# Kernel optimization log

Hardware: AMD Instinct MI355X
Metric: run time of the kernel (lower is better)

The kernel has to match this reference:

```python
"""Two layers of a hybrid causal decoder trunk: parallel short gated convolution and sliding-window GQA with sinks, gated merge, squared-ReLU MLP, sandwich RMSNorm, adaLN conditioning and a shared T5 relative-position bias. One inference step serves a prompt group and a sample group with the same weights.

Inputs:
  x_prompt (BATCH, SEQ, D_MODEL), x_sample (DEC_BATCH, DEC_SEQ, D_MODEL)
  c_prompt (BATCH, D_MODEL), c_sample (DEC_BATCH, D_MODEL)
  state_conv (DEPTH, DEC_BATCH, CONV_WIDTH-1, CONV_DIM): last 2 conv-input rows
  cache_k, cache_v (DEPTH, DEC_BATCH, min(WINDOW, PAST_LEN), N_KV_HEADS, HEAD_DIM): window buffers, oldest first (positions PAST_LEN-128 .. PAST_LEN-1)
  per-layer weights stacked on a leading DEPTH axis, and rel_table (N_BUCKETS, N_HEADS) shared by all layers.
Outputs (tuple):
  y_prompt (BATCH, SEQ, D_MODEL)
  y_sample (DEC_BATCH, DEC_SEQ, D_MODEL)
  conv_prompt (DEPTH, BATCH, CONV_WIDTH-1, CONV_DIM)
  k_prompt, v_prompt (DEPTH, BATCH, min(WINDOW, SEQ), N_KV_HEADS, HEAD_DIM)
  conv_sample (DEPTH, DEC_BATCH, CONV_WIDTH-1, CONV_DIM)
  k_sample, v_sample (DEPTH, DEC_BATCH, min(WINDOW, PAST_LEN), N_KV_HEADS, HEAD_DIM)
"""
import math
import jax, jax.numpy as jnp
from jax import lax

D_MODEL = 1024
BATCH = 4
SEQ = 4096
DEPTH = 2
DEC_BATCH = 128
DEC_SEQ = 8
PAST_LEN = 8192

N_HEADS = 16
N_KV_HEADS = 2
HEAD_DIM = 64
GROUP = N_HEADS // N_KV_HEADS
ATTN_WIDTH = N_HEADS * HEAD_DIM
KV_WIDTH = N_KV_HEADS * HEAD_DIM
CONV_DIM = D_MODEL
CONV_WIDTH = 3
WINDOW = 128
BLOCK = 128
N_BUCKETS = 32
MAX_DISTANCE = 128
D_FF = 4 * D_MODEL
N_BRANCH = 2
N_MOD = 6
RMS_EPS = 1e-6
NEG_INF = -1e30
PROJ_COLS = 3 * CONV_DIM + ATTN_WIDTH + 2 * KV_WIDTH + N_BRANCH * D_MODEL
SPLITS = (CONV_DIM, 2 * CONV_DIM, 3 * CONV_DIM, 3 * CONV_DIM + ATTN_WIDTH,
          3 * CONV_DIM + ATTN_WIDTH + KV_WIDTH, 3 * CONV_DIM + ATTN_WIDTH + 2 * KV_WIDTH)


def rms_norm(x, g):
    xf = x.astype(jnp.float32)
    y = xf * lax.rsqrt(jnp.mean(xf * xf, axis=-1, keepdims=True) + RMS_EPS)
    return (y * g.astype(jnp.float32)).astype(x.dtype)


def rel_bucket(dist):
    n = jnp.maximum(dist, 0)
    max_exact = N_BUCKETS // 2
    nf = jnp.maximum(n, 1).astype(jnp.float32)
    large = max_exact + (jnp.log(nf / max_exact) / math.log(MAX_DISTANCE / max_exact)
                         * (N_BUCKETS - max_exact)).astype(jnp.int32)
    large = jnp.minimum(large, N_BUCKETS - 1)
    return jnp.where(n < max_exact, n, large)


def window_attention(q, k, v, dist, key_ok, rel_table, sinks):
    n, lq = q.shape[:2]
    lk = k.shape[1]
    qg = q.reshape(n, lq, N_KV_HEADS, GROUP, HEAD_DIM)
    s = jnp.einsum('nqkgd,nskd->nkgqs', qg, k, preferred_element_type=jnp.float32) * (HEAD_DIM ** -0.5)
    bias = rel_table[rel_bucket(dist)].astype(jnp.float32)
    bias = jnp.transpose(bias, (2, 0, 1)).reshape(N_KV_HEADS, GROUP, lq, lk)
    valid = (dist >= 0) & (dist < WINDOW)
    mask = valid[None] & key_ok[:, None, :]
    s = jnp.where(mask[:, None, None], s + bias, NEG_INF)
    sink = jnp.broadcast_to(sinks.astype(jnp.float32).reshape(1, N_KV_HEADS, GROUP, 1, 1),
                            s.shape[:-1] + (1,))
    p = jax.nn.softmax(jnp.concatenate([s, sink], axis=-1), axis=-1)[..., :-1]
    o = jnp.einsum('nkgqs,nskd->nqkgd', p.astype(v.dtype), v)
    return o.reshape(n, lq, ATTN_WIDTH)


def prompt_attention(q, k, v, rel_table, sinks):
    b, s = q.shape[:2]
    nb = s // BLOCK
    qb = q.reshape(b * nb, BLOCK, N_HEADS, HEAD_DIM)

    def band(t):
        tb = t.reshape(b, nb, BLOCK, N_KV_HEADS, HEAD_DIM)
        prev = jnp.pad(tb, ((0, 0), (1, 0), (0, 0), (0, 0), (0, 0)))[:, :-1]
        return jnp.concatenate([prev, tb], axis=2).reshape(b * nb, 2 * BLOCK, N_KV_HEADS, HEAD_DIM)

    dist = (jnp.arange(BLOCK)[:, None] + BLOCK) - jnp.arange(2 * BLOCK)[None, :]
    key_ok = (jnp.arange(nb)[:, None] > 0) | (jnp.arange(2 * BLOCK)[None, :] >= BLOCK)
    key_ok = jnp.tile(key_ok, (b, 1))
    o = window_attention(qb, band(k), band(v), dist, key_ok, rel_table, sinks)
    w = min(WINDOW, s)
    return o.reshape(b, s, ATTN_WIDTH), k[:, -w:], v[:, -w:]


def sample_attention(q, k, v, k_buf, v_buf, rel_table, sinks):
    buf = k_buf.shape[1]
    t = q.shape[1]
    kk = jnp.concatenate([k_buf, k.astype(k_buf.dtype)], axis=1)
    vv = jnp.concatenate([v_buf, v.astype(v_buf.dtype)], axis=1)
    q_pos = buf + jnp.arange(t)
    k_pos = jnp.arange(buf + t)
    dist = q_pos[:, None] - k_pos[None, :]
    key_ok = jnp.ones((1, buf + t), dtype=bool)
    o = window_attention(q, kk, vv, dist, key_ok, rel_table, sinks)
    return o, kk[:, -buf:], vv[:, -buf:]


def short_conv(u, prefix, conv_w):
    ext = jnp.concatenate([prefix.astype(u.dtype), u], axis=1)
    L = u.shape[1]
    y = conv_w[0] * ext[:, 0:L]
    for j in range(1, CONV_WIDTH):
        y = y + conv_w[j] * ext[:, j:j + L]
    return y, ext[:, -(CONV_WIDTH - 1):]


def trunk_layer(x, c, conv_prefix, attn_fn, w_ada, b_ada, g_pre1, w_in, conv_w, w_br_conv,
                w_br_attn, w_o, sinks, g_post1, g_pre2, w_ff1, w_ff2, g_post2, rel_table):
    n, L = x.shape[:2]
    mod = jnp.einsum('bd,de->be', jax.nn.silu(c), w_ada) + b_ada
    sh1, sc1, ga1, sh2, sc2, ga2 = [m[:, None, :] for m in jnp.split(mod, N_MOD, axis=-1)]
    h = rms_norm(x, g_pre1) * (1 + sc1) + sh1
    proj = jnp.einsum('bld,de->ble', h, w_in)
    b_g, c_g, xc, q, k, v, gates = jnp.split(proj, SPLITS, axis=-1)
    conv_out, conv_tail = short_conv(c_g * xc, conv_prefix, conv_w)
    y_conv = jnp.einsum('blc,cd->bld', b_g * conv_out, w_br_conv)
    attn_out, k_tail, v_tail = attn_fn(q.reshape(n, L, N_HEADS, HEAD_DIM),
                                       k.reshape(n, L, N_KV_HEADS, HEAD_DIM),
                                       v.reshape(n, L, N_KV_HEADS, HEAD_DIM), rel_table, sinks)
    y_attn = jnp.einsum('bla,ad->bld', attn_out, w_br_attn)
    g_conv, g_attn = jnp.split(jax.nn.sigmoid(gates), N_BRANCH, axis=-1)
    mixed = jnp.einsum('bld,de->ble', g_conv * y_conv + g_attn * y_attn, w_o)
    x = x + ga1 * rms_norm(mixed, g_post1)
    h2 = rms_norm(x, g_pre2) * (1 + sc2) + sh2
    ff = jnp.einsum('blf,fd->bld', jnp.square(jax.nn.relu(jnp.einsum('bld,df->blf', h2, w_ff1))), w_ff2)
    x = x + ga2 * rms_norm(ff, g_post2)
    return x, conv_tail, k_tail, v_tail


def setup_inputs(seed: int = 0) -> dict:
    key = jax.random.key(seed)
    ks = jax.random.split(key, 26)

    def nrm(k, shape, scale):
        return jax.random.normal(k, shape, jnp.float32) * scale

    buf = min(WINDOW, PAST_LEN)
    return {
        "x_prompt": nrm(ks[0], (BATCH, SEQ, D_MODEL), 1.0),
        "x_sample": nrm(ks[1], (DEC_BATCH, DEC_SEQ, D_MODEL), 1.0),
        "c_prompt": nrm(ks[2], (BATCH, D_MODEL), 1.0),
        "c_sample": nrm(ks[3], (DEC_BATCH, D_MODEL), 1.0),
        "state_conv": nrm(ks[4], (DEPTH, DEC_BATCH, CONV_WIDTH - 1, CONV_DIM), 1.0),
        "cache_k": nrm(ks[5], (DEPTH, DEC_BATCH, buf, N_KV_HEADS, HEAD_DIM), 1.0),
        "cache_v": nrm(ks[6], (DEPTH, DEC_BATCH, buf, N_KV_HEADS, HEAD_DIM), 1.0),
        "w_ada": nrm(ks[7], (DEPTH, D_MODEL, N_MOD * D_MODEL), 0.3 * D_MODEL ** -0.5),
        "b_ada": nrm(ks[8], (DEPTH, N_MOD * D_MODEL), 0.02),
        "g_pre1": 1.0 + nrm(ks[9], (DEPTH, D_MODEL), 0.05),
        "w_in": nrm(ks[10], (DEPTH, D_MODEL, PROJ_COLS), D_MODEL ** -0.5),
        "conv_w": nrm(ks[11], (DEPTH, CONV_WIDTH, CONV_DIM), CONV_WIDTH ** -0.5),
        "w_br_conv": nrm(ks[12], (DEPTH, CONV_DIM, D_MODEL), CONV_DIM ** -0.5),
        "w_br_attn": nrm(ks[13], (DEPTH, ATTN_WIDTH, D_MODEL), ATTN_WIDTH ** -0.5),
        "w_o": nrm(ks[14], (DEPTH, D_MODEL, D_MODEL), D_MODEL ** -0.5),
        "sinks": nrm(ks[15], (DEPTH, N_HEADS), 0.5),
        "g_post1": 1.0 + nrm(ks[16], (DEPTH, D_MODEL), 0.05),
        "g_pre2": 1.0 + nrm(ks[17], (DEPTH, D_MODEL), 0.05),
        "w_ff1": nrm(ks[18], (DEPTH, D_MODEL, D_FF), D_MODEL ** -0.5),
        "w_ff2": nrm(ks[19], (DEPTH, D_FF, D_MODEL), D_FF ** -0.5),
        "g_post2": 1.0 + nrm(ks[20], (DEPTH, D_MODEL), 0.05),
        "rel_table": nrm(ks[21], (N_BUCKETS, N_HEADS), 0.5),
    }


def reference(x_prompt, x_sample, c_prompt, c_sample, state_conv, cache_k, cache_v,
              w_ada, b_ada, g_pre1, w_in, conv_w, w_br_conv, w_br_attn, w_o, sinks,
              g_post1, g_pre2, w_ff1, w_ff2, g_post2, rel_table):
    xp, xs = x_prompt, x_sample
    conv_p, k_p, v_p, conv_s, k_s, v_s = [], [], [], [], [], []
    zero_prefix = jnp.zeros((xp.shape[0], CONV_WIDTH - 1, CONV_DIM), xp.dtype)
    for l in range(DEPTH):
        weights = (w_ada[l], b_ada[l], g_pre1[l], w_in[l], conv_w[l], w_br_conv[l], w_br_attn[l],
                   w_o[l], sinks[l], g_post1[l], g_pre2[l], w_ff1[l], w_ff2[l], g_post2[l], rel_table)
        xp, ct, kt, vt = trunk_layer(xp, c_prompt, zero_prefix, prompt_attention, *weights)
        conv_p.append(ct); k_p.append(kt); v_p.append(vt)

        def samp_attn(q, k, v, tbl, snk, kb=cache_k[l], vb=cache_v[l]):
            return sample_attention(q, k, v, kb, vb, tbl, snk)

        xs, ct, kt, vt = trunk_layer(xs, c_sample, state_conv[l], samp_attn, *weights)
        conv_s.append(ct); k_s.append(kt); v_s.append(vt)
    conv_prompt = jnp.stack(conv_p)
    k_prompt = jnp.stack(k_p)
    v_prompt = jnp.stack(v_p)
    conv_sample = jnp.stack(conv_s)
    k_sample = jnp.stack(k_s)
    v_sample = jnp.stack(v_s)
    return (xp, xs, conv_prompt, k_prompt, v_prompt, conv_sample, k_sample, v_sample)
```

## Files before the change

### kernel.hip

```cpp
#include <hip/hip_runtime.h>
#include <cstdio>
#include <cstdint>

#define LAS __attribute__((address_space(3)))
#define GAS __attribute__((address_space(1)))
typedef unsigned short bf16_t;
typedef short bf16x8 __attribute__((ext_vector_type(8)));
typedef short s16x4 __attribute__((ext_vector_type(4)));
typedef float f32x2 __attribute__((ext_vector_type(2)));
typedef float f32x4 __attribute__((ext_vector_type(4)));
typedef float f32x16 __attribute__((ext_vector_type(16)));
typedef unsigned u32x2 __attribute__((ext_vector_type(2)));
typedef unsigned u32x4 __attribute__((ext_vector_type(4)));
typedef __bf16 bf16x2_t __attribute__((ext_vector_type(2)));

#ifndef PHMASK
#define PHMASK 1023
#endif
#ifndef MK_PER_PHASE_LAUNCH
#define MK_PER_PHASE_LAUNCH 0
#endif

constexpr int D = 1024, SEQ = 4096, NB = 4, NS = 128, TS = 8, NH = 16, HD = 64, FF = 4096, NMOD = 6;
constexpr int MP = NB * SEQ, MS = NS * TS, M = MP + MS;
// ... 177 lines not shown
            PG8_WAIT_V(8); PG8_WAIT_L(0); PG8_BAR; PG8_MMA(0, 0, At, B0); PG8_MMA(0, 1, At, B1); PG8_BAR; PG8_SCHED;
            PG8_LDA(At, 1, 1); PG8_STAGE(PG8_SB(1, 0), b3, voffB); PG8_STAGE(PG8_SB(1, 1), b3 + hstepB, voffB); PG8_STAGE(PG8_SA(1, 0), a3, voffA);
            PG8_WAIT_V(8); PG8_WAIT_L(0); PG8_BAR; PG8_MMA(1, 0, At, B0); PG8_MMA(1, 1, At, B1); PG8_BAR; PG8_SCHED;
        }
        if (wr == 0) PG8_BAR;
        E(acc, cur, wr, wc, fr, fq);
        if (!has_next) break;
#pragma unroll
        for (int a = 0; a < 2; ++a)
#pragma unroll
            for (int b = 0; b < 2; ++b)
#pragma unroll
                for (int m = 0; m < 4; ++m)
#pragma unroll
                    for (int n = 0; n < 2; ++n) acc[a][b][m][n] = (f32x4){0.f, 0.f, 0.f, 0.f};
        cur = nxt; cA = nA; cB = nB; ++ui;
        if (wr == 1) PG8_BAR;
    }
    PG8_WAIT_V(0);
    PG8_BAR;
#undef PG8_SA
#undef PG8_SB
#undef PG8_STAGE
#undef PG8_LDA
#undef PG8_LDB
#undef PG8_MMA
#undef PG8_WAIT_V
#undef PG8_WAIT_L
#undef PG8_BAR
#undef PG8_SCHED
#undef PG8_PTRS
}
}

constexpr int NWAVES = 8, NTHR = NWAVES * 64;
constexpr int RING_BYTES = 131072, LDSCTL_OFF = RING_BYTES, MISC_OFF = LDSCTL_OFF + 320, LDS_BYTES = 147456;
constexpr int NPHASE = 18;
constexpr int CW_BAR = 4096;

#define RLX_AGENT __ATOMIC_RELAXED, __HIP_MEMORY_SCOPE_AGENT
#define LDS_WAIT() asm volatile("s_waitcnt lgkmcnt(0)" ::: "memory")
__device__ __forceinline__ unsigned f2bf(float f) { unsigned u = __builtin_bit_cast(unsigned, f); return (u + 0x7fffu + ((u >> 16) & 1u)) >> 16; }
__device__ __forceinline__ unsigned pk2(float lo, float hi) { return f2bf(lo) | (f2bf(hi) << 16); }
using pg8::bf_lo; using pg8::bf_hi; using pg8::cvt_pk_bf16;

#define XB_TMO      128
#define XB_XCNT(j)  (256  + 64 * (j))
#define XB_XSUB(j)  (1280 + 64 * (j))
#define XB_XGEN(j)  (2304 + 64 * (j))
#define XB_TOP      3328
#define XB_TOPGEN   3392
#define XCD_BAR_WORDS 3456
#define XB_SPIN_CAP (1u << 18)
__device__ __forceinline__ unsigned xb_ld(unsigned* p)              { return __hip_atomic_load(p, __ATOMIC_RELAXED, __HIP_MEMORY_SCOPE_AGENT); }
__device__ __forceinline__ unsigned xb_add(unsigned* p, unsigned v) { return __hip_atomic_fetch_add(p, v, __ATOMIC_RELAXED, __HIP_MEMORY_SCOPE_AGENT); }
__device__ __forceinline__ unsigned xb_xcc_id() { return (unsigned)__builtin_amdgcn_s_getreg((3 << 11) | 20) & 0xFu; }
#define XB_SPIN(cond, bar) do { unsigned _sp = 0; while (cond) { __builtin_amdgcn_s_sleep(1); \
    if ((++_sp & 255u) == 0u) { if (xb_ld(&(bar)[XB_TMO])) break; if (_sp > XB_SPIN_CAP) { atomicAdd(&(bar)[XB_TMO], 1u); break; } } } } while (0)
struct XcdBarrier { unsigned* bar; unsigned x; volatile LAS unsigned* st; };
__device__ __forceinline__ XcdBarrier xcd_barrier_post(unsigned* bar, volatile LAS unsigned* st) {
    XcdBarrier b; b.bar = bar; b.x = xb_xcc_id(); b.st = st;
    if (threadIdx.x == 0) (void)xb_add(&bar[XB_XCNT(b.x)], 1u);
    return b;
}
__device__ __forceinline__ void xcd_barrier_complete(unsigned* bar, unsigned x, unsigned& nloc, unsigned& nx) {
    const unsigned G = gridDim.x * gridDim.y * gridDim.z;
    unsigned sum, cnt, mine, sp = 0u;
    for (;;) {
        sum = 0u; cnt = 0u; mine = 0u;
#pragma unroll 1
        for (unsigned j = 0; j < 16; ++j) { const unsigned c = xb_ld(&bar[XB_XCNT(j)]); sum += c; cnt += (c > 0u) ? 1u : 0u; mine = (j == x) ? c : mine; }
        if (sum == G) break;
        __builtin_amdgcn_s_sleep(1);
        if ((++sp & 255u) == 0u) { if (xb_ld(&bar[XB_TMO])) break; if (sp > XB_SPIN_CAP) { atomicAdd(&bar[XB_TMO], 1u); break; } }
    }
    nloc = mine > 0u ? mine : 1u; nx = cnt > 0u ? cnt : 1u;
}
__device__ __forceinline__ void xcd_barrier(const XcdBarrier& b) {
    asm volatile("s_waitcnt vmcnt(0)" ::: "memory");
    __syncthreads();
    if (threadIdx.x == 0) {
        unsigned* bar = b.bar;
        __builtin_amdgcn_s_waitcnt(0);
        unsigned nloc = b.st[0], nx = b.st[1];
        if (nloc == 0u) { xcd_barrier_complete(bar, b.x, nloc, nx); b.st[0] = nloc; b.st[1] = nx; }
        const unsigned old = xb_add(&bar[XB_XSUB(b.x)], 1u);
        const unsigned gen = old / nloc;
        if (old + 1u == (gen + 1u) * nloc) {
            __builtin_amdgcn_fence(__ATOMIC_RELEASE, "agent");
            asm volatile("s_waitcnt vmcnt(0)" ::: "memory");
            const unsigned og = xb_add(&bar[XB_TOP], 1u);
            const unsigned tg = og / nx;
            if (og + 1u == (tg + 1u) * nx) xb_add(&bar[XB_TOPGEN], 1u);
            else XB_SPIN(xb_ld(&bar[XB_TOPGEN]) == tg, bar);
            __builtin_amdgcn_fence(__ATOMIC_ACQUIRE, "agent");
            xb_add(&bar[XB_XGEN(b.x)], 1u);
            asm volatile("s_waitcnt vmcnt(0)" ::: "memory");
        } else {
            XB_SPIN(xb_ld(&bar[XB_XGEN(b.x)]) == gen, bar);
            __builtin_amdgcn_fence(__ATOMIC_ACQUIRE, "agent");
            asm volatile("s_waitcnt vmcnt(0)" ::: "memory");
        }
    }
    __syncthreads();
}

struct Args { const float* in[22]; float* out; unsigned char* ws; int ph_lo, ph_hi; };
typedef const __attribute__((address_space(4))) Args* ArgsP;
__device__ __forceinline__ ArgsP args_ptr() { ArgsP p = (ArgsP)__builtin_amdgcn_kernarg_segment_ptr(); asm volatile("" : "+s"(p)); return p; }

__device__ __forceinline__ float wave_sum(float v) {
#pragma unroll
    for (int o = 1; o < 64; o <<= 1) v += __shfl_xor(v, o);
    return v;
}

__device__ __forceinline__ int win_dst_row(int c) {
    if (c >= 1024 && c < 3072) { const int x = c >= 2048, ch = c - 1024 - 1024 * x; return 1024 + 256 * (ch >> 7) + 128 * x + (ch & 127); }
    return c;
}
__device__ __forceinline__ void transpose_item(const float* W, int K, int N, bf16_t* WT, int row_off, bool perm_in, LAS float* scr, int item, int lane) {
    const int nblk = N / 32, kb = item / nblk, nb = item % nblk, k0 = 64 * kb, n0 = 32 * nb;
#pragma unroll 8
    for (int i = 0; i < 32; ++i) { const int kk = 2 * i + (lane >> 5); scr[kk * 33 + (lane & 31)] = W[(size_t)(k0 + kk) * N + n0 + (lane & 31)]; }
    LDS_WAIT(); asm volatile("" ::: "memory");
    const int c = lane & 7;
    const int r0 = row_off + (perm_in ? win_dst_row(n0) : n0);
#pragma unroll
    for (int j = 0; j < 4; ++j) { const int n = (lane >> 3) + 8 * j; const LAS float* s = scr + (8 * c) * 33 + n;
        u32x4 o; o.x = pk2(s[0 * 33], s[1 * 33]); o.y = pk2(s[2 * 33], s[3 * 33]); o.z = pk2(s[4 * 33], s[5 * 33]); o.w = pk2(s[6 * 33], s[7 * 33]);
        *(u32x4*)(WT + (size_t)(r0 + n) * K + k0 + 8 * c) = o; }
    LDS_WAIT(); asm volatile("" ::: "memory");
}
__device__ __forceinline__ void convert_weights(ArgsP a, int l, int which, LAS unsigned char* lds, int gw, int NGW, int wave, int lane) {
    LAS float* scr = (LAS float*)(lds + wave * 16384);
    bf16_t* WB = (bf16_t*)(a->ws + WS_W);
    constexpr int IT_IN = (D / 64) * (PIN / 32), IT_SQ = (D / 64) * (D / 32), IT_1 = (D / 64) * (FF / 32), IT_2 = (FF / 64) * (D / 32);
    const int n_in = (which & 1) ? IT_IN : 0, n_c = (which & 2) ? IT_SQ : 0, n_a = n_c, n_o = (which & 4) ? IT_SQ : 0, n_1 = (which & 8) ? IT_1 : 0, n_2 = (which & 16) ? IT_2 : 0;
    const int total = n_in + n_c + n_a + n_o + n_1 + n_2;
#pragma unroll 1
    for (int it = gw; it < total; it += NGW) {
        int r = it;
        if (r < n_in) { transpose_item(a->in[I_WIN] + (size_t)l * D * PIN, D, PIN, WB + WE_IN, 0, true, scr, r, lane); continue; } r -= n_in;
        if (r < n_c) { transpose_item(a->in[I_WBC] + (size_t)l * D * D, D, D, WB + WE_CA, 0, false, scr, r, lane); continue; } r -= n_c;
        if (r < n_a) { transpose_item(a->in[I_WBA] + (size_t)l * D * D, D, D, WB + WE_CA, 1024, false, scr, r, lane); continue; } r -= n_a;
        if (r < n_o) { transpose_item(a->in[I_WO] + (size_t)l * D * D, D, D, WB + WE_O, 0, false, scr, r, lane); continue; } r -= n_o;
        if (r < n_1) { transpose_item(a->in[I_WFF1] + (size_t)l * D * FF, D, FF, WB + WE_1, 0, false, scr, r, lane); continue; } r -= n_1;
        transpose_item(a->in[I_WFF2] + (size_t)l * FF * D, FF, D, WB + WE_2, 0, false, scr, r, lane);
    }
}

__device__ __forceinline__ void mod_item(ArgsP a, int item, LAS unsigned char* lds, int tid) {
    const int l = item / 128, col0 = (item % 128) * 48;
    LAS float* sc = (LAS float*)lds;
    const float* W = a->in[I_WADA] + (size_t)l * D * (NMOD * D);
    const int col = tid % 48, rg = tid / 48;
    const bool active = rg < 10;
    float acc[14];
#pragma unroll
    for (int r = 0; r < 14; ++r) acc[r] = 0.f;
    for (int ch = 0; ch < 8; ++ch) {
        __syncthreads();
        for (int idx = tid; idx < NMROW * 128; idx += NTHR) { const int row = idx >> 7, dd = idx & 127;
            const float c = row < NB ? a->in[I_CP][row * D + ch * 128 + dd] : a->in[I_CS][(row - NB) * D + ch * 128 + dd];
            sc[row * 132 + dd] = c * __builtin_amdgcn_rcpf(1.0f + __builtin_amdgcn_exp2f(-c * LOG2E)); }
        __syncthreads();
        if (active) {
            for (int d4 = 0; d4 < 32; ++d4) {
                const float* wp = W + (size_t)(ch * 128 + d4 * 4) * (NMOD * D) + col0 + col;
                const float w0 = wp[0], w1 = wp[NMOD * D], w2 = wp[2 * NMOD * D], w3 = wp[3 * NMOD * D];
#pragma unroll
                for (int r = 0; r < 14; ++r) { const int row = rg * 14 + r; const int rr = row < NMROW ? row : NMROW - 1;
                    const f32x4 s = *(const LAS f32x4*)(sc + rr * 132 + d4 * 4);
                    acc[r] += s[0] * w0 + s[1] * w1 + s[2] * w2 + s[3] * w3; }
            }
        }
    }
    if (active) {
        float* mod = (float*)(a->ws + WS_MOD) + (size_t)l * NMROW * (NMOD * D);
        const float bb = a->in[I_BADA][l * NMOD * D + col0 + col];
#pragma unroll
        for (int r = 0; r < 14; ++r) { const int row = rg * 14 + r; if (row < NMROW) mod[(size_t)row * (NMOD * D) + col0 + col] = acc[r] + bb; }
    }
    __syncthreads();
}

__device__ __forceinline__ int t5_bucket(int n) {
    if (n < 16) return n;
    const float v = logf((float)n / 16.0f) / 2.0794415416798357f * 16.0f;
    int b = 16 + (int)v; return b < 31 ? b : 31;
}

__device__ __forceinline__ int mod_row(int m) { return m < MP ? (m >> 12) : NB + ((m - MP) >> 3); }
__device__ __forceinline__ void modnorm_store(const f32x4 (&v)[4], float ss, const float* g, const float* sh, const float* sc, bf16_t* hrow, int lane) {
    const float rstd = 1.0f / sqrtf(ss * (1.0f / D) + RMS_EPS);
#pragma unroll
    for (int j = 0; j < 4; ++j) { const int c = 4 * lane + 256 * j;
        const f32x4 gg = *(const f32x4*)(g + c), s1 = *(const f32x4*)(sc + c), s0 = *(const f32x4*)(sh + c);
        const f32x4 y = (v[j] * rstd * gg) * (s1 + 1.0f) + s0;
        u32x2 o; o.x = cvt_pk_bf16(y[0], y[1]); o.y = cvt_pk_bf16(y[2], y[3]); *(u32x2*)(hrow + c) = o; }
}
__device__ __forceinline__ float sumsq4(const f32x4 (&v)[4]) { float s = 0.f;
#pragma unroll
    for (int j = 0; j < 4; ++j) s += (v[j][0] * v[j][0] + v[j][1] * v[j][1]) + (v[j][2] * v[j][2] + v[j][3] * v[j][3]);
    return wave_sum(s); }

namespace att {
constexpr int LDS_K = 0, LDS_V = 32768, LDS_BIAS = 65536;
__device__ __forceinline__ int crow(int r, int hi) { return (r & 3) + 8 * (r >> 2) + 4 * hi; }
__device__ __forceinline__ s16x4 vtr(const LAS unsigned char* p) { return __builtin_bit_cast(s16x4, __builtin_amdgcn_ds_read_tr16_b64_v4i16((LAS s16x4*)p)); }
__device__ __forceinline__ u32x4 pack8(const float* p) { const f32x4 a = *(const f32x4*)p, b = *(const f32x4*)(p + 4); u32x4 w; w.x = pk2(a[0], a[1]); w.y = pk2(a[2], a[3]); w.z = pk2(b[0], b[1]); w.w = pk2(b[2], b[3]); return w; }

__device__ __forceinline__ void unit(LAS unsigned char* lds, bf16_t* proj, const float* biasT, const float* sinks_l, int kh, bool is_sample, int qrow0, int krow0, bool first_blk,
                                     const float* ck, const float* cv, int tid, int wave, int lane) {
    __syncthreads();
    if (!is_sample) {
        const int kbeg = first_blk ? 128 : 0;
#pragma unroll 1
        for (int idx = kbeg * 8 + tid; idx < 256 * 8; idx += NTHR) { const int kap = idx >> 3, ch = idx & 7;
            const bf16_t* src = proj + (size_t)(krow0 + kap) * LD + PC_K + kh * 64 + ch * 8;
            const u32x4 kv = *(const u32x4*)src, vv = *(const u32x4*)(src + (PC_V - PC_K));
            *(LAS u32x4*)(lds + LDS_K + kap * 128 + ((ch ^ (kap & 7)) << 4)) = kv;
            *(LAS u32x4*)(lds + LDS_V + kap * 128 + (ch << 4)) = vv; }
    } else {
#pragma unroll 1
        for (int idx = tid; idx < 128 * 8; idx += NTHR) { const int kap = idx >> 3, ch = idx & 7;
            const u32x4 kv = pack8(ck + kap * 128 + kh * 64 + ch * 8), vv = pack8(cv + kap * 128 + kh * 64 + ch * 8);
            *(LAS u32x4*)(lds + LDS_K + kap * 128 + ((ch ^ (kap & 7)) << 4)) = kv;
            *(LAS u32x4*)(lds + LDS_V + kap * 128 + (ch << 4)) = vv; }
        if (tid < 256) { const int kap = 128 + (tid >> 3), ch = tid & 7;
            const bf16_t* src = proj + (size_t)(qrow0 + ((tid >> 3) & 7)) * LD + PC_K + kh * 64 + ch * 8;
            u32x4 kv = *(const u32x4*)src, vv = *(const u32x4*)(src + (PC_V - PC_K));
            const bool z = kap >= 136; const u32x4 zero = {0u, 0u, 0u, 0u}; kv = z ? zero : kv; vv = z ? zero : vv;
            *(LAS u32x4*)(lds + LDS_K + kap * 128 + ((ch ^ (kap & 7)) << 4)) = kv;
            *(LAS u32x4*)(lds + LDS_V + kap * 128 + (ch << 4)) = vv; }
    }
    LAS float* biasL = (LAS float*)(lds + LDS_BIAS);
#pragma unroll 1
    for (int idx = tid; idx < 8 * 128; idx += NTHR) biasL[idx] = biasT[kh * 8 * 128 + idx];
    __syncthreads();
    const int h = kh * 8 + wave, r32 = lane & 31, hi = lane >> 5;
    const float sinkL = sinks_l[h] * LOG2E;
    const LAS unsigned char* vbase = lds + LDS_V + (4 * hi + ((lane & 15) >> 2)) * 128 + (16 * ((lane >> 4) & 1) + 4 * (lane & 3)) * 2;
    const LAS float* bw = biasL + wave * 128;
    const int nqt = is_sample ? 1 : 4;
#pragma unroll 1
    for (int i = 0; i < nqt; ++i) {
        const int qr = is_sample ? qrow0 + (r32 & 7) : qrow0 + 32 * i + r32;
        bf16_t* qp = proj + (size_t)qr * LD + PC_Q + h * 64;
        bf16x8 qf[4];
#pragma unroll
        for (int ks = 0; ks < 4; ++ks) qf[ks] = *(const bf16x8*)(qp + 16 * ks + 8 * hi);
        f32x16 p[5];
#pragma unroll
        for (int j = 0; j < 5; ++j) {
            const int jt = i + j; const bool skip = first_blk && jt < 4;
            f32x16 acc;
#pragma unroll
            for (int r = 0; r < 16; ++r) acc[r] = 0.f;
            if (!skip) {
#pragma unroll
                for (int ks = 0; ks < 4; ++ks) { const bf16x8 kf = *(const LAS bf16x8*)(lds + LDS_K + (32 * jt + r32) * 128 + (((2 * ks + hi) ^ (r32 & 7)) << 4));
                    acc = __builtin_amdgcn_mfma_f32_32x32x16_bf16(kf, qf[ks], acc, 0, 0, 0); }
#pragma unroll
                for (int r = 0; r < 16; ++r) { const int dd = 128 - 32 * j + r32 - crow(r, hi); const bool valid = (unsigned)dd < 128u;
                    const float b = bw[dd & 127]; acc[r] = valid ? acc[r] + b : NEG; }
            } else {
#pragma unroll
                for (int r = 0; r < 16; ++r) acc[r] = NEG;
            }
            p[j] = acc;
        }
        float mx = sinkL;
#pragma unroll
        for (int j = 0; j < 5; ++j)
#pragma unroll
            for (int r = 0; r < 16; ++r) mx = fmaxf(mx, p[j][r]);
        mx = fmaxf(mx, __shfl_xor(mx, 32));
        float sum = 0.f;
#pragma unroll
        for (int j = 0; j < 5; ++j)
#pragma unroll
            for (int r = 0; r < 16; ++r) { const float e = __builtin_amdgcn_exp2f(p[j][r] - mx); p[j][r] = e; sum += e; }
        sum += __shfl_xor(sum, 32);
        const float inv = 1.0f / (sum + __builtin_amdgcn_exp2f(sinkL - mx));
        f32x16 o0, o1;
#pragma unroll
        for (int r = 0; r < 16; ++r) { o0[r] = 0.f; o1[r] = 0.f; }
#pragma unroll
        for (int j = 0; j < 5; ++j) {
            const int jt = i + j; const bool skip = first_blk && jt < 4;
            if (!skip) {
#pragma unroll
                for (int s = 0; s < 2; ++s) {
                    u32x4 pw; pw.x = cvt_pk_bf16(p[j][8 * s + 0], p[j][8 * s + 1]); pw.y = cvt_pk_bf16(p[j][8 * s + 2], p[j][8 * s + 3]);
                    pw.z = cvt_pk_bf16(p[j][8 * s + 4], p[j][8 * s + 5]); pw.w = cvt_pk_bf16(p[j][8 * s + 6], p[j][8 * s + 7]);
                    const bf16x8 pf = __builtin_bit_cast(bf16x8, pw);
                    const LAS unsigned char* vp = vbase + (32 * jt + 16 * s) * 128;
                    const s16x4 a0 = vtr(vp), a1 = vtr(vp + 8 * 128), b0 = vtr(vp + 64), b1 = vtr(vp + 8 * 128 + 64);
                    const bf16x8 vf0 = {a0[0], a0[1], a0[2], a0[3], a1[0], a1[1], a1[2], a1[3]}, vf1 = {b0[0], b0[1], b0[2], b0[3], b1[0], b1[1], b1[2], b1[3]};
                    o0 = __builtin_amdgcn_mfma_f32_32x32x16_bf16(vf0, pf, o0, 0, 0, 0);
                    o1 = __builtin_amdgcn_mfma_f32_32x32x16_bf16(vf1, pf, o1, 0, 0, 0);
                }
            }
        }
        if (!is_sample || r32 < 8) {
#pragma unroll
            for (int g4 = 0; g4 < 4; ++g4) {
                u32x2 w0, w1;
                w0.x = cvt_pk_bf16(o0[4 * g4] * inv, o0[4 * g4 + 1] * inv); w0.y = cvt_pk_bf16(o0[4 * g4 + 2] * inv, o0[4 * g4 + 3] * inv);
                w1.x = cvt_pk_bf16(o1[4 * g4] * inv, o1[4 * g4 + 1] * inv); w1.y = cvt_pk_bf16(o1[4 * g4 + 2] * inv, o1[4 * g4 + 3] * inv);
                *(u32x2*)(qp + 8 * g4 + 4 * hi) = w0; *(u32x2*)(qp + 32 + 8 * g4 + 4 * hi) = w1;
            }
        }
    }
}
}

#define WSP(T, off) ((T*)(a->ws + (off)))
__global__ void __launch_bounds__(NTHR, 2) trunk_fwd(Args kargs) {
    extern __shared__ __attribute__((aligned(16))) unsigned char lds_raw[];
    LAS unsigned char* lds = (LAS unsigned char*)lds_raw;
    volatile LAS unsigned* MISC = (volatile LAS unsigned*)(lds + MISC_OFF);
    const int G = gridDim.x, bx = blockIdx.x;
    const int vcu = (G % 8 == 0) ? (bx % 8) * (G / 8) + bx / 8 : bx;
    for (int u = threadIdx.x; u < (LDS_BYTES - LDSCTL_OFF) / 4; u += NTHR) ((LAS unsigned*)(lds + LDSCTL_OFF))[u] = 0u;
    __syncthreads();
    XcdBarrier bar; bar.bar = nullptr; bar.x = 0; bar.st = MISC + 8;
    if (!MK_PER_PHASE_LAUNCH) { ArgsP a = args_ptr(); bar = xcd_barrier_post((unsigned*)(a->ws + WS_CTL) + CW_BAR, MISC + 8); }
    const int ph_lo = kargs.ph_lo, ph_hi = kargs.ph_hi;

    for (int ph = ph_lo; ph < ph_hi; ++ph) {
        ArgsP a = args_ptr();
        int tid = threadIdx.x; asm volatile("" : "+v"(tid));
        const int lane = tid & 63, wave = __builtin_amdgcn_readfirstlane(tid >> 6);
// ... 173 lines not shown
```

Before: 2.243 ms.

## Compute adaLN modulation GEMM with bf16 MFMA instead of scalar fp32 FMAs

Rewrites the adaLN modulation item so each block stages a 1024x48 slice of the fp32 w_ada weights into LDS as bf16. Each wave then computes SiLU(c) on the fly, packs it to bf16 and runs 16x16x32 MFMAs, reading B fragments with transposing LDS reads. This replaces the scalar fp32 loop that re-staged the conditioning through LDS in 8 chunks. The cost of the change is reduced precision, since both weights and activations are rounded to bf16, and an imbalance where wave 0 handles two M-tiles.

```diff
diff --git a/kernel.hip b/kernel.hip
--- a/kernel.hip
+++ b/kernel.hip
@@ -353,35 +353,52 @@
 
 __device__ __forceinline__ void mod_item(ArgsP a, int item, LAS unsigned char* lds, int tid) {
     const int l = item / 128, col0 = (item % 128) * 48;
-    LAS float* sc = (LAS float*)lds;
-    const float* W = a->in[I_WADA] + (size_t)l * D * (NMOD * D);
-    const int col = tid % 48, rg = tid / 48;
-    const bool active = rg < 10;
-    float acc[14];
-#pragma unroll
-    for (int r = 0; r < 14; ++r) acc[r] = 0.f;
-    for (int ch = 0; ch < 8; ++ch) {
-        __syncthreads();
-        for (int idx = tid; idx < NMROW * 128; idx += NTHR) { const int row = idx >> 7, dd = idx & 127;
-            const float c = row < NB ? a->in[I_CP][row * D + ch * 128 + dd] : a->in[I_CS][(row - NB) * D + ch * 128 + dd];
-            sc[row * 132 + dd] = c * __builtin_amdgcn_rcpf(1.0f + __builtin_amdgcn_exp2f(-c * LOG2E)); }
-        __syncthreads();
-        if (active) {
-            for (int d4 = 0; d4 < 32; ++d4) {
-                const float* wp = W + (size_t)(ch * 128 + d4 * 4) * (NMOD * D) + col0 + col;
-                const float w0 = wp[0], w1 = wp[NMOD * D], w2 = wp[2 * NMOD * D], w3 = wp[3 * NMOD * D];
-#pragma unroll
-                for (int r = 0; r < 14; ++r) { const int row = rg * 14 + r; const int rr = row < NMROW ? row : NMROW - 1;
-                    const f32x4 s = *(const LAS f32x4*)(sc + rr * 132 + d4 * 4);
-                    acc[r] += s[0] * w0 + s[1] * w1 + s[2] * w2 + s[3] * w3; }
+    const int lane = tid & 63, wave = __builtin_amdgcn_readfirstlane(tid >> 6);
+    const float* W = a->in[I_WADA] + (size_t)l * D * (NMOD * D) + col0;
+    __syncthreads();
+    {
+        f32x4 w[24];
+#pragma unroll
+        for (int p = 0; p < 24; ++p) { const int idx = p * NTHR + tid, k = idx / 12, c4 = idx - k * 12; w[p] = *(const f32x4*)(W + (size_t)k * (NMOD * D) + c4 * 4); }
+#pragma unroll
+        for (int p = 0; p < 24; ++p) { const int idx = p * NTHR + tid, k = idx / 12, c4 = idx - k * 12;
+            u32x2 o; o.x = cvt_pk_bf16(w[p][0], w[p][1]); o.y = cvt_pk_bf16(w[p][2], w[p][3]); *(LAS u32x2*)(lds + k * 96 + c4 * 8) = o; }
+    }
+    __syncthreads();
+    const float* cp = a->in[I_CP]; const float* cs = a->in[I_CS];
+    const int fr = lane & 15, fq = lane >> 4;
+    const LAS unsigned char* bbase = lds + (8 * fq + ((lane & 15) >> 2)) * 96 + (lane & 3) * 8;
+    const int nmt = wave == 0 ? 2 : 1;
+    float* mod = (float*)(a->ws + WS_MOD) + (size_t)l * NMROW * (NMOD * D) + col0;
+    const float* bb = a->in[I_BADA] + l * NMOD * D + col0;
+#pragma unroll 1
+    for (int mi = 0; mi < nmt; ++mi) {
+        const int mt = mi == 0 ? wave : 8;
+        int row = 16 * mt + fr; row = row < NMROW ? row : NMROW - 1;
+        const float* crow_ = row < NB ? cp + (size_t)row * D : cs + (size_t)(row - NB) * D;
+        f32x4 acc[3];
+#pragma unroll
+        for (int n = 0; n < 3; ++n) acc[n] = (f32x4){0.f, 0.f, 0.f, 0.f};
+#pragma unroll 4
+        for (int ks = 0; ks < 32; ++ks) {
+            const f32x4 c0 = *(const f32x4*)(crow_ + 32 * ks + 8 * fq), c1 = *(const f32x4*)(crow_ + 32 * ks + 8 * fq + 4);
+            float sv[8] = {c0[0], c0[1], c0[2], c0[3], c1[0], c1[1], c1[2], c1[3]};
+#pragma unroll
+            for (int e = 0; e < 8; ++e) sv[e] = sv[e] * __builtin_amdgcn_rcpf(1.0f + __builtin_amdgcn_exp2f(-sv[e] * LOG2E));
+            u32x4 aw; aw.x = cvt_pk_bf16(sv[0], sv[1]); aw.y = cvt_pk_bf16(sv[2], sv[3]); aw.z = cvt_pk_bf16(sv[4], sv[5]); aw.w = cvt_pk_bf16(sv[6], sv[7]);
+            const bf16x8 af = __builtin_bit_cast(bf16x8, aw);
+#pragma unroll
+            for (int n = 0; n < 3; ++n) {
+                const LAS unsigned char* bp = bbase + (32 * ks) * 96 + n * 32;
+                const s16x4 b0 = __builtin_bit_cast(s16x4, __builtin_amdgcn_ds_read_tr16_b64_v4i16((LAS s16x4*)bp)), b1 = __builtin_bit_cast(s16x4, __builtin_amdgcn_ds_read_tr16_b64_v4i16((LAS s16x4*)(bp + 4 * 96)));
+                const bf16x8 bf = {b0[0], b0[1], b0[2], b0[3], b1[0], b1[1], b1[2], b1[3]};
+                acc[n] = __builtin_amdgcn_mfma_f32_16x16x32_bf16(af, bf, acc[n], 0, 0, 0);
             }
         }
-    }
-    if (active) {
-        float* mod = (float*)(a->ws + WS_MOD) + (size_t)l * NMROW * (NMOD * D);
-        const float bb = a->in[I_BADA][l * NMOD * D + col0 + col];
-#pragma unroll
-        for (int r = 0; r < 14; ++r) { const int row = rg * 14 + r; if (row < NMROW) mod[(size_t)row * (NMOD * D) + col0 + col] = acc[r] + bb; }
+#pragma unroll
+        for (int n = 0; n < 3; ++n) { const float bv = bb[16 * n + fr];
+#pragma unroll
+            for (int r = 0; r < 4; ++r) { const int orow = 16 * mt + 4 * fq + r; if (orow < NMROW) mod[(size_t)orow * (NMOD * D) + 16 * n + fr] = acc[n][r] + bv; } }
     }
     __syncthreads();
 }
```

After: 2.004 ms. -10.6%, faster.
